# Kernel optimization log

Measured on AMD Instinct MI355X. Metric: run time of the kernel, lower is better.

Reference implementation:

```python
import jax, jax.numpy as jnp
from jax import lax
import numpy as np

D_MODEL = 1024
BATCH = 8
SEQ = 2048
DEPTH = 4

GRID_W = 64
CTX_LEN = 256
N_MOD = 6
MLA_H = 4
MLA_NOPE = 64
MLA_ROPE = 32
MLA_V = 64
MLA_Q_LORA = 256
MLA_KV_LORA = 128
Q_BLOCK = 128
ROPE_THETA = 10000.0
NA_H = 4
NA_D = 64
NA_W = NA_H * NA_D
NA_ROWS = 8
NA_COLS = 16
DN_H = 4
DN_D = 128
DN_W = DN_H * DN_D
DN_CONV = 5
DN_CHUNK = 64
DN_PROJ = 4 * DN_W + 4 * DN_H
IN_W = MLA_Q_LORA + MLA_KV_LORA + MLA_ROPE + 3 * NA_W + DN_PROJ
MIX_W = MLA_H * MLA_V + NA_W + DN_W
FFN_HIDDEN = -(-8 * D_MODEL // (3 * 256)) * 256
EPS = 1e-6


def rms_norm(x, g):
    xf = x.astype(jnp.float32)
    y = xf * lax.rsqrt(jnp.mean(xf * xf, axis=-1, keepdims=True) + EPS)
    return (y * g.astype(jnp.float32)).astype(x.dtype)


def l2_norm(x):
    xf = x.astype(jnp.float32)
    return xf * lax.rsqrt(jnp.sum(xf * xf, axis=-1, keepdims=True) + EPS)


def modulate(h, shift, scale):
    return h * (1 + scale) + shift


def split_in(p):
    sizes = [MLA_Q_LORA, MLA_KV_LORA, MLA_ROPE, NA_W, NA_W, NA_W, DN_PROJ]
    offs = [int(o) for o in np.cumsum(sizes)[:-1]]
    return jnp.split(p, offs, axis=-1)


def axial_rope_tables(n_tok):
    t = jnp.arange(n_tok)
    pos = jnp.stack([t // GRID_W, t % GRID_W], axis=-1).astype(jnp.float32)
    n_freq = MLA_ROPE // 4
    inv = jnp.power(ROPE_THETA, -jnp.arange(n_freq, dtype=jnp.float32) / n_freq)
    ang = pos[:, :, None] * inv
    return jnp.cos(ang), jnp.sin(ang)


def apply_axial_rope(x, cos, sin):
    B, T, H, R = x.shape
    xa = x.astype(jnp.float32).reshape(B, T, H, 2, 2, R // 4)
    x1, x2 = xa[..., 0, :], xa[..., 1, :]
    c, s = cos[None, :, None], sin[None, :, None]
    y = jnp.stack([x1 * c - x2 * s, x1 * s + x2 * c], axis=-2)
    return y.reshape(B, T, H, R).astype(x.dtype)


def softmax_attention(q, k, v, scale):
    s = jnp.einsum('bqhd,bkhd->bhqk', q, k).astype(jnp.float32) * scale
    p = jax.nn.softmax(s, axis=-1).astype(v.dtype)
    return jnp.einsum('bhqk,bkhd->bqhd', p, v)


def blocked_attention(q, k, v, scale):
    B, T, H, d = q.shape
    nb = T // Q_BLOCK
    qb = q.reshape(B, nb, Q_BLOCK, H, d).transpose(1, 0, 2, 3, 4)
    out = lax.map(lambda blk: softmax_attention(blk, k, v, scale), qb)
    return out.transpose(1, 0, 2, 3, 4).reshape(B, T, H, v.shape[-1])


def mla_mixer(q_c, kv_c, k_pe, cq_c, ckv_c, ck_pe, g_q, g_kv, w_q_up, w_kv_up, cos, sin, need_ctx):
    B, T, _ = q_c.shape
    scale = (MLA_NOPE + MLA_ROPE) ** -0.5

    def q_heads(qc):
        return (rms_norm(qc, g_q) @ w_q_up).reshape(qc.shape[0], qc.shape[1], MLA_H, MLA_NOPE + MLA_ROPE)

    def kv_heads(kvc, pe):
        kv = (rms_norm(kvc, g_kv) @ w_kv_up).reshape(kvc.shape[0], kvc.shape[1], MLA_H, MLA_NOPE + MLA_V)
        pe = jnp.broadcast_to(pe, kv.shape[:3] + (MLA_ROPE,))
        return jnp.concatenate([kv[..., :MLA_NOPE], pe], axis=-1), kv[..., MLA_NOPE:]

    q = q_heads(q_c)
    q = jnp.concatenate([q[..., :MLA_NOPE], apply_axial_rope(q[..., MLA_NOPE:], cos, sin)], axis=-1)
    k, v = kv_heads(kv_c, apply_axial_rope(k_pe[:, :, None, :], cos, sin))
    ck, cv = kv_heads(ckv_c, ck_pe[:, :, None, :])
    keys = jnp.concatenate([ck, k], axis=1)
    vals = jnp.concatenate([cv, v], axis=1)
    out = blocked_attention(q, keys, vals, scale).reshape(B, T, MLA_H * MLA_V)
    if not need_ctx:
        return out, None
    cq = q_heads(cq_c)
    c_out = softmax_attention(cq, ck, cv, scale).reshape(cq.shape[0], cq.shape[1], MLA_H * MLA_V)
    return out, c_out


def na_mixer(q, k, v, cq, ck, cv, rel_bias, need_ctx):
    B, T, _ = q.shape
    rows = T // GRID_W
    kh = min(NA_ROWS, rows)
    heads = lambda t: t.reshape(t.shape[0], t.shape[1], NA_H, NA_D)
    q, k, v, cq, ck, cv = heads(q), heads(k), heads(v), heads(cq), heads(ck), heads(cv)
    grid = lambda t: t.reshape(B, rows, GRID_W, NA_H, NA_D)
    qg, kg, vg = grid(q), grid(k), grid(v)
    r = jnp.arange(rows)
    row_idx = jnp.clip(r - kh // 2, 0, rows - kh)[:, None] + jnp.arange(kh)[None, :]
    kb, vb = kg[:, row_idx], vg[:, row_idx]
    col = jnp.arange(GRID_W)
    col_start = jnp.clip(col - NA_COLS // 2, 0, GRID_W - NA_COLS)
    col_ok = (col[None, :] >= col_start[:, None]) & (col[None, :] < col_start[:, None] + NA_COLS)
    dr_i = row_idx - r[:, None] + NA_ROWS - 1
    dc_i = jnp.clip(col[None, :] - col[:, None] + NA_COLS - 1, 0, 2 * NA_COLS - 2)
    bias = rel_bias[:, dr_i[:, None, :, None], dc_i[None, :, None, :]].astype(jnp.float32)
    scale = NA_D ** -0.5
    s_loc = jnp.einsum('brqhd,brjkhd->bhrqjk', qg, kb).astype(jnp.float32) * scale + bias
    s_loc = jnp.where(col_ok[:, None, :], s_loc, -jnp.inf).reshape(B, NA_H, rows, GRID_W, kh * GRID_W)
    s_ctx = jnp.einsum('brqhd,bchd->bhrqc', qg, ck).astype(jnp.float32) * scale
    p = jax.nn.softmax(jnp.concatenate([s_loc, s_ctx], axis=-1), axis=-1).astype(v.dtype)
    p_loc = p[..., :kh * GRID_W].reshape(B, NA_H, rows, GRID_W, kh, GRID_W)
    p_ctx = p[..., kh * GRID_W:]
    o = (jnp.einsum('bhrqjk,brjkhd->brqhd', p_loc, vb)
         + jnp.einsum('bhrqc,bchd->brqhd', p_ctx, cv)).reshape(B, T, NA_W)
    if not need_ctx:
        return o, None
    c_out = softmax_attention(cq, ck, cv, scale).reshape(cq.shape[0], cq.shape[1], NA_W)
    return o, c_out


def centred_depthwise_conv(x, w):
    K = w.shape[0]
    return lax.conv_general_dilated(x, w[:, None, :], window_strides=(1,), padding=[(K // 2, K // 2)],
                                    dimension_numbers=('NWC', 'WIO', 'NWC'), feature_group_count=x.shape[-1])


def chunk_gated_delta_rule(q, k, v, g, beta, state, with_out):
    f32 = jnp.float32
    B, T, H, dk = q.shape
    dv = v.shape[-1]
    N = T // DN_CHUNK

    def blocks(t):
        t = t.astype(f32).reshape((B, N, DN_CHUNK, H) + t.shape[3:])
        return jnp.moveaxis(t, 3, 1)

    q = blocks(q) * dk ** -0.5
    k, v, g, beta = blocks(k), blocks(v), blocks(g), blocks(beta)
    gc = jnp.cumsum(g, axis=-1)
    idx = jnp.arange(DN_CHUNK)
    lower = idx[:, None] >= idx[None, :]
    strict = idx[:, None] > idx[None, :]
    decay = jnp.exp(jnp.where(lower, gc[..., :, None] - gc[..., None, :], -jnp.inf))
    kb = k * beta[..., None]
    L = jnp.where(strict, jnp.einsum('bhnid,bhnjd->bhnij', kb, k) * decay, 0.0)
    eye = jnp.eye(DN_CHUNK, dtype=f32)
    tinv = lax.linalg.triangular_solve(L + eye, jnp.broadcast_to(eye, L.shape), left_side=True,
                                       lower=True, unit_diagonal=True)
    u = tinv @ (v * beta[..., None])
    w = tinv @ (kb * jnp.exp(gc)[..., None])
    k_tail = k * jnp.exp(gc[..., -1:] - gc)[..., None]
    g_last = jnp.exp(gc[..., -1])
    mv = lambda t: jnp.moveaxis(t, 2, 0)
    xs = (mv(u), mv(w), mv(k_tail), mv(g_last))
    if with_out:
        q_dec = q * jnp.exp(gc)[..., None]
        a_intra = jnp.einsum('bhnid,bhnjd->bhnij', q, k) * decay
        xs = xs + (mv(q_dec), mv(a_intra))

    def step(S, xn):
        v_new = xn[0] - xn[1] @ S
        S_new = S * xn[3][..., None, None] + jnp.swapaxes(xn[2], -1, -2) @ v_new
        if with_out:
            return S_new, xn[4] @ S + xn[5] @ v_new
        return S_new, None

    S, o = lax.scan(step, state.astype(f32), xs)
    if with_out:
        o = o.transpose(1, 0, 3, 2, 4).reshape(B, T, H, dv)
    return o, S


def gated_deltanet_mixer(p, pc, conv_w, a_log, dt_bias, g_out, need_ctx):
    def prep(t):
        B, T, _ = t.shape
        qkv = jax.nn.silu(centred_depthwise_conv(t[..., :3 * DN_W], conv_w))
        q, k, v = [s.reshape(B, T, DN_H, DN_D) for s in jnp.split(qkv, 3, axis=-1)]
        a = t[..., 4 * DN_W:4 * DN_W + 2 * DN_H].reshape(B, T, 2, DN_H).astype(jnp.float32)
        b = t[..., 4 * DN_W + 2 * DN_H:].reshape(B, T, 2, DN_H).astype(jnp.float32)
        g = -jnp.exp(a_log.astype(jnp.float32)) * jax.nn.softplus(a + dt_bias.astype(jnp.float32))
        return l2_norm(q), l2_norm(k), v, g, jax.nn.sigmoid(b)

    def direction(seq, d):
        q, k, v, g, beta = seq
        f = (lambda t: jnp.flip(t, axis=1)) if d == 1 else (lambda t: t)
        return f(q), f(k), f(v), f(g[:, :, d]), f(beta[:, :, d])

    lat, cseq = prep(p), prep(pc)
    B = p.shape[0]
    o_lat, o_ctx = 0.0, 0.0
    for d in range(2):
        s0 = jnp.zeros((B, DN_H, DN_D, DN_D), jnp.float32)
        oc, s_ctx = chunk_gated_delta_rule(*direction(cseq, d), s0, need_ctx)
        ol, _ = chunk_gated_delta_rule(*direction(lat, d), s_ctx, True)
        o_lat = o_lat + (jnp.flip(ol, axis=1) if d == 1 else ol)
        if need_ctx:
            o_ctx = o_ctx + (jnp.flip(oc, axis=1) if d == 1 else oc)

    def out_gate(o, t):
        z = t[..., 3 * DN_W:4 * DN_W].reshape(o.shape).astype(jnp.float32)
        return (rms_norm(o, g_out) * jax.nn.silu(z)).reshape(o.shape[0], o.shape[1], DN_W).astype(t.dtype)

    return out_gate(o_lat, p), (out_gate(o_ctx, pc) if need_ctx else None)


def swiglu(h, w_gate, w_up, w_down):
    return (jax.nn.silu(h @ w_gate) * (h @ w_up)) @ w_down


def setup_inputs(seed: int = 0) -> dict:
    key = jax.random.key(seed)
    ks = jax.random.split(key, 24)
    nrm = lambda k, shape, s: jax.random.normal(k, shape, jnp.float32) * s
    gain = lambda k, shape: 1.0 + 0.1 * jax.random.normal(k, shape, jnp.float32)
    dt = jnp.exp(jax.random.uniform(ks[15], (DEPTH, 2, DN_H), jnp.float32, np.log(1e-3), np.log(1e-1)))
    return {
        "x": nrm(ks[0], (BATCH, SEQ, D_MODEL), 1.0),
        "c": nrm(ks[1], (BATCH, D_MODEL), 1.0),
        "ctx": nrm(ks[2], (BATCH, CTX_LEN, D_MODEL), 1.0),
        "c_ctx": nrm(ks[3], (D_MODEL,), 1.0),
        "w_ada": nrm(ks[4], (DEPTH, D_MODEL, N_MOD * D_MODEL), 0.5 * D_MODEL ** -0.5),
        "b_ada": nrm(ks[5], (DEPTH, N_MOD * D_MODEL), 0.01),
        "g_mix": gain(ks[6], (DEPTH, D_MODEL)),
        "w_in": nrm(ks[7], (DEPTH, D_MODEL, IN_W), D_MODEL ** -0.5),
# ... rest of the reference not shown
```

## Files before the change

### kernel.hip

```cpp
#include <hip/hip_runtime.h>
#include <hip/hip_bf16.h>
#include <hip/hip_cooperative_groups.h>
#include <cstdio>
namespace cg = cooperative_groups;

#define DEVI __device__ __forceinline__
typedef unsigned short bf16_t;
typedef short bf16x8 __attribute__((ext_vector_type(8)));
typedef float f32x16 __attribute__((ext_vector_type(16)));

constexpr int M_LAT = 16384, M_CTX = 2048, M_ALL = 18432;
constexpr int DM = 1024, INW = 3248, INWP = 3328, FFN = 2816;
constexpr int C_MQ = 0, C_MKV = 256, C_MPE = 384, C_NQ = 416, C_NK = 672, C_NV = 928, C_DN = 1184;
constexpr int C_DZ = C_DN + 1536, C_DA = C_DN + 2048;

constexpr size_t OFF_WIN = 0;
constexpr size_t OFF_WOUT = OFF_WIN + (size_t)INWP * 1024 * 2;
constexpr size_t OFF_WGU = OFF_WOUT + (size_t)1024 * 1024 * 2;
constexpr size_t OFF_WDN = OFF_WGU + (size_t)2 * FFN * 1024 * 2;
constexpr size_t OFF_WQUP = OFF_WDN + (size_t)1024 * FFN * 2;
constexpr size_t OFF_WKVUP = OFF_WQUP + (size_t)384 * 256 * 2;
constexpr size_t OFF_MOD = OFF_WKVUP + (size_t)512 * 128 * 2;
constexpr size_t OFF_ROPE = OFF_MOD + (size_t)4 * 9 * 6144 * 4;
constexpr size_t OFF_X = OFF_ROPE + (size_t)2048 * 16 * 2 * 4;
// ... 332 lines not shown
    const int n8 = K / 16;
    const uint4* ap = (const uint4*)(A + (size_t)(m0 + row) * lda + hf * (K / 2));
    float ss = 0.f;
    for (int i = 0; i < n8; ++i) {
      uint4 u = ap[i];
      float a0 = bflo(u.x), a1 = bfhi(u.x), a2 = bflo(u.y), a3 = bfhi(u.y), a4 = bflo(u.z), a5 = bfhi(u.z),
            a6 = bflo(u.w), a7 = bfhi(u.w);
      ss += a0 * a0 + a1 * a1 + a2 * a2 + a3 * a3 + a4 * a4 + a5 * a5 + a6 * a6 + a7 * a7;
    }
    ss += __shfl_xor(ss, 1);
    if (hf == 0) rsv[row] = rsqrtf(ss / (float)K + 1e-6f);
  }
  const bf16_t* Ap = A + (size_t)(m0 + lr) * lda + lc;
  const bf16_t* Bp = BT + (size_t)(n0 + lr) * K + lc;
  uint4 ra0, ra1, ra2, ra3, rb0, rb1, rb2, rb3;
#define G_LOAD()                                  \
  ra0 = *(const uint4*)(Ap);                      \
  ra1 = *(const uint4*)(Ap + (size_t)32 * lda);   \
  ra2 = *(const uint4*)(Ap + (size_t)64 * lda);   \
  ra3 = *(const uint4*)(Ap + (size_t)96 * lda);   \
  rb0 = *(const uint4*)(Bp);                      \
  rb1 = *(const uint4*)(Bp + (size_t)32 * K);     \
  rb2 = *(const uint4*)(Bp + (size_t)64 * K);     \
  rb3 = *(const uint4*)(Bp + (size_t)96 * K);
#define S_WRITE(ST)                                                   \
  {                                                                   \
    bf16_t* wa = sbase + (ST) * STAGE + lr * 72 + lc;                 \
    bf16_t* wb = wa + 128 * 72;                                       \
    *(uint4*)(wa) = ra0;                                              \
    *(uint4*)(wa + 32 * 72) = ra1;                                    \
    *(uint4*)(wa + 64 * 72) = ra2;                                    \
    *(uint4*)(wa + 96 * 72) = ra3;                                    \
    *(uint4*)(wb) = rb0;                                              \
    *(uint4*)(wb + 32 * 72) = rb1;                                    \
    *(uint4*)(wb + 64 * 72) = rb2;                                    \
    *(uint4*)(wb + 96 * 72) = rb3;                                    \
  }
  const int nk = K / 64;
  G_LOAD()
  S_WRITE(0)
  if (nk > 1) {
    Ap += 64;
    Bp += 64;
    G_LOAD()
  }
  f32x16 acc[2][2];
#pragma unroll
  for (int i = 0; i < 2; ++i)
#pragma unroll
    for (int j = 0; j < 2; ++j)
#pragma unroll
      for (int r = 0; r < 16; ++r) acc[i][j][r] = 0.f;
  __syncthreads();
  for (int kt = 0; kt < nk; ++kt) {
    const int cur = kt & 1;
    const bf16_t* pa = sbase + cur * STAGE + (wm * 64 + (lane & 31)) * 72 + (lane >> 5) * 8;
    const bf16_t* pb = sbase + cur * STAGE + 128 * 72 + (wn * 64 + (lane & 31)) * 72 + (lane >> 5) * 8;
    bf16x8 fa00 = *(const bf16x8*)(pa), fa01 = *(const bf16x8*)(pa + 32 * 72);
    bf16x8 fb00 = *(const bf16x8*)(pb), fb01 = *(const bf16x8*)(pb + 32 * 72);
    bf16x8 fa10 = *(const bf16x8*)(pa + 16), fa11 = *(const bf16x8*)(pa + 32 * 72 + 16);
    bf16x8 fb10 = *(const bf16x8*)(pb + 16), fb11 = *(const bf16x8*)(pb + 32 * 72 + 16);
    bf16x8 fa20 = *(const bf16x8*)(pa + 32), fa21 = *(const bf16x8*)(pa + 32 * 72 + 32);
    bf16x8 fb20 = *(const bf16x8*)(pb + 32), fb21 = *(const bf16x8*)(pb + 32 * 72 + 32);
    bf16x8 fa30 = *(const bf16x8*)(pa + 48), fa31 = *(const bf16x8*)(pa + 32 * 72 + 48);
    bf16x8 fb30 = *(const bf16x8*)(pb + 48), fb31 = *(const bf16x8*)(pb + 32 * 72 + 48);
    __builtin_amdgcn_sched_barrier(0);
    __builtin_amdgcn_s_setprio(1);
#define MM4(A0, A1, B0, B1)                                                           \
  acc[0][0] = __builtin_amdgcn_mfma_f32_32x32x16_bf16(A0, B0, acc[0][0], 0, 0, 0);    \
  acc[0][1] = __builtin_amdgcn_mfma_f32_32x32x16_bf16(A0, B1, acc[0][1], 0, 0, 0);    \
  acc[1][0] = __builtin_amdgcn_mfma_f32_32x32x16_bf16(A1, B0, acc[1][0], 0, 0, 0);    \
  acc[1][1] = __builtin_amdgcn_mfma_f32_32x32x16_bf16(A1, B1, acc[1][1], 0, 0, 0);
    MM4(fa00, fa01, fb00, fb01)
    MM4(fa10, fa11, fb10, fb11)
    MM4(fa20, fa21, fb20, fb21)
    MM4(fa30, fa31, fb30, fb31)
#undef MM4
    __builtin_amdgcn_s_setprio(0);
    __builtin_amdgcn_sched_barrier(0);
    if (kt + 1 < nk) {
      S_WRITE(cur ^ 1)
      if (kt + 2 < nk) {
        Ap += 64;
        Bp += 64;
        G_LOAD()
      }
    }
    __syncthreads();
  }
#undef G_LOAD
#undef S_WRITE
  const int ci = lane & 31;
  const int rbase = m0 + wm * 64 + 4 * (lane >> 5);
  const int cbase = n0 + wn * 64;
  if (EPI == EPI_P) {
    bf16_t* P = (bf16_t*)(p.ws + OFF_P);
    float* AB = (float*)(p.ws + OFF_AB);
    bf16_t* sO = (bf16_t*)smem;
#pragma unroll
    for (int mt = 0; mt < 2; ++mt)
#pragma unroll
      for (int nt = 0; nt < 2; ++nt)
#pragma unroll
        for (int r = 0; r < 16; ++r) {
          const int rl = wm * 64 + 4 * (lane >> 5) + mt * 32 + (r & 3) + 8 * (r >> 2);
          const int cl = wn * 64 + nt * 32 + ci;
          const float v = acc[mt][nt][r];
          sO[rl * 136 + cl] = f2bf(v);
          const int col = n0 + cl;
          if (col >= C_DA && col < C_DA + 16) AB[(size_t)(m0 + rl) * 16 + col - C_DA] = v;
        }
    __syncthreads();
#pragma unroll
    for (int e = 0; e < 8; ++e) {
      const int c = tid + 256 * e, rl = c >> 4, ch = c & 15;
      *(uint4*)(P + (size_t)(m0 + rl) * INWP + n0 + ch * 8) = *(const uint4*)(sO + rl * 136 + ch * 8);
    }
    bf16_t* NVT = (bf16_t*)(p.ws + OFF_NVT);
#pragma unroll
    for (int mt = 0; mt < 2; ++mt)
#pragma unroll
      for (int nt = 0; nt < 2; ++nt) {
        const int base = cbase + nt * 32;
        if (base >= C_NV && base < C_NV + 256) {
          const int hv = (base - C_NV) >> 6, dv = ((base - C_NV) & 63) + ci;
#pragma unroll
          for (int g = 0; g < 4; ++g) {
            const int row0 = rbase + mt * 32 + 8 * g;
            int bb, key0;
            if (row0 < M_LAT) { bb = row0 >> 11; key0 = 256 + (row0 & 2047); }
            else { bb = (row0 - M_LAT) >> 8; key0 = (row0 - M_LAT) & 255; }
            uint2 u;
            u.x = pack2(acc[mt][nt][4 * g + 0], acc[mt][nt][4 * g + 1]);
            u.y = pack2(acc[mt][nt][4 * g + 2], acc[mt][nt][4 * g + 3]);
            *(uint2*)(NVT + ((size_t)(bb * 4 + hv) * 64 + dv) * 2304 + key0) = u;
          }
        }
      }
  } else if (EPI == EPI_QUP) {
    bf16_t* QH = (bf16_t*)(p.ws + OFF_QH);
    const float* rc = (const float*)(p.ws + OFF_ROPE);
    const float* rsn = rc + 2048 * 16;
// ... 169 lines not shown
    HALF_STEP(32)
  }
#undef HALF_STEP
#undef MM8
#undef LOAD_AB
  const int ci = lane & 31;
  const int rbase = m0 + wm * 64 + 4 * (lane >> 5);
  const int cbase = n0 + wn * 128;
  if (EPI == EPI_P) {
    bf16_t* P = (bf16_t*)(p.ws + OFF_P);
    float* AB = (float*)(p.ws + OFF_AB);
    bf16_t* NVT = (bf16_t*)(p.ws + OFF_NVT);
#pragma unroll
    for (int mt = 0; mt < 2; ++mt)
#pragma unroll
      for (int nt = 0; nt < 4; ++nt) {
        const int base = cbase + nt * 32;
#pragma unroll
        for (int r = 0; r < 16; ++r) {
          int row = rbase + mt * 32 + (r & 3) + 8 * (r >> 2);
          int col = base + ci;
          float v = acc[mt][nt][r];
          P[(size_t)row * INWP + col] = f2bf(v);
          if (col >= C_DA && col < C_DA + 16) AB[(size_t)row * 16 + col - C_DA] = v;
        }
        if (base >= C_NV && base < C_NV + 256) {
          const int hv = (base - C_NV) >> 6, dv = ((base - C_NV) & 63) + ci;
#pragma unroll
          for (int g = 0; g < 4; ++g) {
            const int row0 = rbase + mt * 32 + 8 * g;
            int bb, key0;
            if (row0 < M_LAT) { bb = row0 >> 11; key0 = 256 + (row0 & 2047); }
            else { bb = (row0 - M_LAT) >> 8; key0 = (row0 - M_LAT) & 255; }
            uint2 u;
            u.x = pack2(acc[mt][nt][4 * g + 0], acc[mt][nt][4 * g + 1]);
            u.y = pack2(acc[mt][nt][4 * g + 2], acc[mt][nt][4 * g + 3]);
            *(uint2*)(NVT + ((size_t)(bb * 4 + hv) * 64 + dv) * 2304 + key0) = u;
          }
        }
      }
  } else if (EPI == EPI_GU) {
    bf16_t* ACT = (bf16_t*)(p.ws + OFF_P);
#pragma unroll
    for (int mt = 0; mt < 2; ++mt)
#pragma unroll
      for (int pr = 0; pr < 2; ++pr)
#pragma unroll
        for (int r = 0; r < 16; ++r) {
          int row = rbase + mt * 32 + (r & 3) + 8 * (r >> 2);
          float gt = acc[mt][2 * pr][r], up = acc[mt][2 * pr + 1][r];
          float a = silu_f(gt) * up;
          ACT[(size_t)row * FFN + ((cbase >> 6) + pr) * 32 + ci] = f2bf(a);
        }
  }
}

__device__ void kpe_item(const Params& p, int it) {
  const int tid = otid();
  const bf16_t* P = (const bf16_t*)(p.ws + OFF_P);
  bf16_t* KH = (bf16_t*)(p.ws + OFF_KH);
  const float* rc = (const float*)(p.ws + OFF_ROPE);
  const float* rsn = rc + 2048 * 16;
  const int row = it * 8 + (tid >> 5), i = tid & 31;
  float v = bf2f(P[(size_t)row * INWP + C_MPE + i]);
  float o = __shfl_xor(v, 8);
  if (row < M_LAT) {
    int t = row & 2047;
    int a = i >> 4, hf = (i >> 3) & 1, j = i & 7;
    float c = rc[t * 16 + a * 8 + j], s = rsn[t * 16 + a * 8 + j];
    v = hf ? (o * s + v * c) : (v * c - o * s);
  }
  bf16_t bv = f2bf(v);
  int bb, key;
  if (row < M_LAT) { bb = row >> 11; key = 256 + (row & 2047); }
  else { bb = (row - M_LAT) >> 8; key = (row - M_LAT) & 255; }
#pragma unroll
  for (int h = 0; h < 4; ++h) KH[((size_t)(bb * 4 + h) * 2304 + key) * 96 + 64 + i] = bv;
}

__device__ void dn_prep(const Params& p, int l, int it, char* smem) {
  float* buf = (float*)smem;
  float* nrm = buf + 8 * 1536;
  const int tid = otid();
  const bf16_t* P = (const bf16_t*)(p.ws + OFF_P);
  bf16_t* DQ = (bf16_t*)(p.ws + OFF_DNQKV);
  const int r0 = it * 8;
  int seq_lo, seq_hi;
  if (r0 < M_LAT) {
    seq_lo = (r0 >> 11) << 11;
    seq_hi = seq_lo + 2048;
  } else {
    int rr = r0 - M_LAT;
    seq_lo = M_LAT + ((rr >> 8) << 8);
    seq_hi = seq_lo + 256;
  }
  const float* cw = p.conv_w + (size_t)l * 5 * 1536;
  __syncthreads();
  for (int c6 = 0; c6 < 6; ++c6) {
    const int ch = c6 * 256 + tid;
    float w0 = cw[ch], w1 = cw[1536 + ch], w2 = cw[2 * 1536 + ch], w3 = cw[3 * 1536 + ch], w4 = cw[4 * 1536 + ch];
    float xw[12];
#pragma unroll
    for (int j = 0; j < 12; ++j) {
      int r = r0 - 2 + j;
      xw[j] = (r >= seq_lo && r < seq_hi) ? bf2f(P[(size_t)r * INWP + C_DN + ch]) : 0.f;
    }
// ... 307 lines not shown
      v0[r] = bf2f(sV[t0 * 136 + w * 32 + li]);
      v1[r] = bf2f(sV[(32 + t0) * 136 + w * 32 + li]);
    }
    __syncthreads();
    {
      const int i0 = tid >> 3, c8 = tid & 7;
      *(uint2*)(sT + i0 * 68 + c8 * 8) = make_uint2(tq0.x, tq0.y);
      *(uint2*)(sT + i0 * 68 + c8 * 8 + 4) = make_uint2(tq0.z, tq0.w);
      *(uint2*)(sT + (i0 + 32) * 68 + c8 * 8) = make_uint2(tq1.x, tq1.y);
      *(uint2*)(sT + (i0 + 32) * 68 + c8 * 8 + 4) = make_uint2(tq1.z, tq1.w);
    }
    {
      const int mi = w >> 1, ni = w & 1;
      f32x16 a;
#pragma unroll
      for (int r = 0; r < 16; ++r) a[r] = 0.f;
      if (!(mi == 0 && ni == 1)) {
#pragma unroll
        for (int ks = 0; ks < 8; ++ks) {
          bf16x8 qa = *(const bf16x8*)(sQ + (mi * 32 + li) * 136 + ks * 16 + hh * 8);
          bf16x8 kb = *(const bf16x8*)(sK + (ni * 32 + li) * 136 + ks * 16 + hh * 8);
          a = __builtin_amdgcn_mfma_f32_32x32x16_bf16(qa, kb, a, 0, 0, 0);
        }
      }
#pragma unroll
      for (int r = 0; r < 16; ++r) {
        const int i = mi * 32 + rowmap(r, hh), j = ni * 32 + li;
        float val = (i >= j) ? a[r] * qscale * __expf(sg[i] - sg[j]) : 0.f;
        sA[i * 68 + j] = f2bf(val);
      }
    }
    __syncthreads();
    f32x16 ks0, ks1;
#pragma unroll
    for (int r = 0; r < 16; ++r) { ks0[r] = 0.f; ks1[r] = 0.f; }
    {
      const bf16_t* ka = sK + li * 136 + 4 * hh;
#define K_STEP(OFFS, SX, SS)                                                                           \
  {                                                                                                    \
    bf16x8 sb = pack8(SX, SS);                                                                         \
    ks0 = __builtin_amdgcn_mfma_f32_32x32x16_bf16(ld_perm(ka + (OFFS)), sb, ks0, 0, 0, 0);             \
    ks1 = __builtin_amdgcn_mfma_f32_32x32x16_bf16(ld_perm(ka + 32 * 136 + (OFFS)), sb, ks1, 0, 0, 0);  \
  }
      K_STEP(0, S0, 0) K_STEP(16, S0, 1) K_STEP(32, S1, 0) K_STEP(48, S1, 1)
      K_STEP(64, S2, 0) K_STEP(80, S2, 1) K_STEP(96, S3, 0) K_STEP(112, S3, 1)
#undef K_STEP
    }
#pragma unroll
    for (int r = 0; r < 16; ++r) {
      const int t0 = rowmap(r, hh), t1 = 32 + t0;
      v0[r] = sbt[t0] * (v0[r] - seg[t0] * ks0[r]);
      v1[r] = sbt[t1] * (v1[r] - seg[t1] * ks1[r]);
    }
    __builtin_amdgcn_sched_barrier(0);
    bf16x8 rb00 = pack8(v0, 0), rb01 = pack8(v0, 1), rb10 = pack8(v1, 0), rb11 = pack8(v1, 1);
    f32x16 n0, n1;
#pragma unroll
    for (int r = 0; r < 16; ++r) { n0[r] = 0.f; n1[r] = 0.f; }
    {
      const bf16_t* ta = sT + li * 68 + 4 * hh;
      n0 = __builtin_amdgcn_mfma_f32_32x32x16_bf16(ld_perm(ta + 0), rb00, n0, 0, 0, 0);
      n0 = __builtin_amdgcn_mfma_f32_32x32x16_bf16(ld_perm(ta + 16), rb01, n0, 0, 0, 0);
      const bf16_t* tb = ta + 32 * 68;
      n1 = __builtin_amdgcn_mfma_f32_32x32x16_bf16(ld_perm(tb + 0), rb00, n1, 0, 0, 0);
      n1 = __builtin_amdgcn_mfma_f32_32x32x16_bf16(ld_perm(tb + 16), rb01, n1, 0, 0, 0);
      n1 = __builtin_amdgcn_mfma_f32_32x32x16_bf16(ld_perm(tb + 32), rb10, n1, 0, 0, 0);
      n1 = __builtin_amdgcn_mfma_f32_32x32x16_bf16(ld_perm(tb + 48), rb11, n1, 0, 0, 0);
    }
    __builtin_amdgcn_sched_barrier(0);
    f32x16 o0, o1;
#pragma unroll
    for (int r = 0; r < 16; ++r) { o0[r] = 0.f; o1[r] = 0.f; }
    {
      const bf16_t* qa = sQ + li * 136 + 4 * hh;
#define Q_STEP(OFFS, SX, SS)                                                                           \
  {                                                                                                    \
    bf16x8 sb = pack8(SX, SS);                                                                         \
    o0 = __builtin_amdgcn_mfma_f32_32x32x16_bf16(ld_perm(qa + (OFFS)), sb, o0, 0, 0, 0);               \
    o1 = __builtin_amdgcn_mfma_f32_32x32x16_bf16(ld_perm(qa + 32 * 136 + (OFFS)), sb, o1, 0, 0, 0);    \
  }
      Q_STEP(0, S0, 0) Q_STEP(16, S0, 1) Q_STEP(32, S1, 0) Q_STEP(48, S1, 1)
      Q_STEP(64, S2, 0) Q_STEP(80, S2, 1) Q_STEP(96, S3, 0) Q_STEP(112, S3, 1)
#undef Q_STEP
    }
#pragma unroll
    for (int r = 0; r < 16; ++r) {
      const int t0 = rowmap(r, hh), t1 = 32 + t0;
      o0[r] *= seg[t0] * qscale;
      o1[r] *= seg[t1] * qscale;
    }
    {
      bf16x8 nb00 = pack8(n0, 0), nb01 = pack8(n0, 1), nb10 = pack8(n1, 0), nb11 = pack8(n1, 1);
      const bf16_t* aa = sA + li * 68 + 4 * hh;
      o0 = __builtin_amdgcn_mfma_f32_32x32x16_bf16(ld_perm(aa + 0), nb00, o0, 0, 0, 0);
      o0 = __builtin_amdgcn_mfma_f32_32x32x16_bf16(ld_perm(aa + 16), nb01, o0, 0, 0, 0);
      const bf16_t* ab = aa + 32 * 68;
      o1 = __builtin_amdgcn_mfma_f32_32x32x16_bf16(ld_perm(ab + 0), nb00, o1, 0, 0, 0);
      o1 = __builtin_amdgcn_mfma_f32_32x32x16_bf16(ld_perm(ab + 16), nb01, o1, 0, 0, 0);
      o1 = __builtin_amdgcn_mfma_f32_32x32x16_bf16(ld_perm(ab + 32), nb10, o1, 0, 0, 0);
      o1 = __builtin_amdgcn_mfma_f32_32x32x16_bf16(ld_perm(ab + 48), nb11, o1, 0, 0, 0);
    }
    __syncthreads();
#pragma unroll
    for (int r = 0; r < 16; ++r) {
      const int t0 = rowmap(r, hh);
      sQ[t0 * 136 + w * 32 + li] = f2bf(o0[r]);
      sQ[(32 + t0) * 136 + w * 32 + li] = f2bf(o1[r]);
    }
#pragma unroll
    for (int r = 0; r < 16; ++r) {
      const int t0 = rowmap(r, hh), t1 = 32 + t0;
      n0[r] *= sdt[t0];
      n1[r] *= sdt[t1];
    }
    {
      bf16x8 nb00 = pack8(n0, 0), nb01 = pack8(n0, 1), nb10 = pack8(n1, 0), nb11 = pack8(n1, 1);
      const float eg63 = seg[63];
#pragma unroll
      for (int r = 0; r < 16; ++r) { S0[r] *= eg63; S1[r] *= eg63; S2[r] *= eg63; S3[r] *= eg63; }
      __builtin_amdgcn_sched_barrier(0);
      SCAN_LOADS(min(n + 1, 35))
      __builtin_amdgcn_sched_barrier(0);
      const bf16_t* kt = sKT + li * 68 + 4 * hh;
#define S_UPD(SX, DKT)                                                                                   \
  SX = __builtin_amdgcn_mfma_f32_32x32x16_bf16(ld_perm(kt + (DKT) * 32 * 68 + 0), nb00, SX, 0, 0, 0);    \
  SX = __builtin_amdgcn_mfma_f32_32x32x16_bf16(ld_perm(kt + (DKT) * 32 * 68 + 16), nb01, SX, 0, 0, 0);   \
  SX = __builtin_amdgcn_mfma_f32_32x32x16_bf16(ld_perm(kt + (DKT) * 32 * 68 + 32), nb10, SX, 0, 0, 0);   \
  SX = __builtin_amdgcn_mfma_f32_32x32x16_bf16(ld_perm(kt + (DKT) * 32 * 68 + 48), nb11, SX, 0, 0, 0);
      S_UPD(S0, 0) S_UPD(S1, 1) S_UPD(S2, 2) S_UPD(S3, 3)
#undef S_UPD
    }
    __syncthreads();
    {
      bf16_t* obase = d ? (Pw + C_DN + h * 128) : (MIX + 512 + h * 128);
      const int ostride = d ? INWP : 1024;
#pragma unroll
      for (int e = 0; e < 4; ++e) {
        const int idx = tid + 256 * e, tok = idx >> 4, c8 = idx & 15;
        const int row = rstart + rsign * tok;
        *(uint4*)(obase + (size_t)row * ostride + c8 * 8) = *(const uint4*)(sQ + tok * 136 + c8 * 8);
      }
    }
  }
#undef SCAN_LOADS
#undef SCAN_ROW0
  __builtin_amdgcn_s_setprio(0);
}

__device__ void phaseC(const Params& p, int l, char* smem) {
  const int nb = gridDim.x, bid = blockIdx.x;
  const bf16_t* P = (const bf16_t*)(p.ws + OFF_P);
  constexpr int T0 = 1152, T1 = T0 + 144 * 3, T2 = T1 + 144 * 4, T3 = T2 + M_ALL / 8;
  for (int it = bid; it < T3; it += nb) {
    if (it < T0) {
      dn_chunk_prep(p, l, it, smem);
    } else if (it < T1) {
      int i = it - T0;
      if (l == 3 && i >= 128 * 3) continue;
      gemm_tile<EPI_QUP>(p, l, P + C_MQ, INWP, (const bf16_t*)(p.ws + OFF_WQUP), 256, (i / 3) * 128, (i % 3) * 128, 0,
                         smem);
    } else if (it < T2) {
      int i = it - T1;
      gemm_tile<EPI_KVUP>(p, l, P + C_MKV, INWP, (const bf16_t*)(p.ws + OFF_WKVUP), 128, (i / 4) * 128, (i % 4) * 128,
                          0, smem);
    } else {
      kpe_item(p, it - T2);
    }
  }
}

__device__ void mla_flash(const Params& p, int item, char* smem) {
  bf16_t* sK = (bf16_t*)smem;
  bf16_t* sV = sK + 64 * 104;
  const int tid = otid(), lane = tid & 63, w = tid >> 6;
  const int li = lane & 31, hh = lane >> 5;
// ... 494 lines not shown
  *(uint4*)(MIX + (size_t)row * 1024 + 512 + h * 128 + cb) = u;
}

__device__ void final_item(const Params& p, int item) {
  const int w = otid() >> 6, lane = otid() & 63;
  const int row = item * 4 + w;
  const float4* xr = (const float4*)((const float*)(p.ws + OFF_X) + (size_t)row * 1024);
  float4 v[4];
  float ss = 0.f;
#pragma unroll
  for (int i = 0; i < 4; ++i) {
    v[i] = xr[lane + 64 * i];
    ss += v[i].x * v[i].x + v[i].y * v[i].y + v[i].z * v[i].z + v[i].w * v[i].w;
  }
  ss = wave_sum(ss);
  const float r = rsqrtf(ss * (1.f / 1024.f) + 1e-6f);
  const float4* g4 = (const float4*)p.g_final;
  float4* o4 = (float4*)(p.out + (size_t)row * 1024);
#pragma unroll
  for (int i = 0; i < 4; ++i) {
    float4 gg = g4[lane + 64 * i];
    float4 y;
    y.x = v[i].x * r * gg.x; y.y = v[i].y * r * gg.y; y.z = v[i].z * r * gg.z; y.w = v[i].w * r * gg.w;
    o4[lane + 64 * i] = y;
  }
}

constexpr int N_PHASES = 1 + 9 * 4 + 1;

__global__ void __launch_bounds__(256, 2) mega(Params p) {
  __shared__ __attribute__((aligned(16))) char smem[SMEM_BYTES];
  cg::grid_group grid = cg::this_grid();
  const int nb = gridDim.x, bid = blockIdx.x;
  __shared__ uint4 xb_words;
  if (threadIdx.x == 0) xb_words = make_uint4(0u, 0u, 0u, 0u);
  __syncthreads();
  XcdBarrier xb = xcd_barrier_post((unsigned*)(p.ws + OFF_BAR), (volatile LAS unsigned*)&xb_words);
#ifdef PROBE_S
  bool again = false;
#endif
  for (int ph = p.ph_lo; ph < p.ph_hi; ++ph) {
    if (ph == 0) {
      phase0(p, smem);
    } else if (ph == N_PHASES - 1) {
      for (int it = bid; it < M_LAT / 4; it += nb) final_item(p, it);
    } else {
      const int l = (ph - 1) / 9, s = (ph - 1) % 9;
      if (s == 0) {
        phaseA(p, l, smem);
      } else if (s == 1) {
        for (int it = bid; it < 144 * 13; it += nb) {
          int mt, nt;
          tile_map(it, 13, mt, nt);
          gemm_wide<EPI_P>(p, l, (const bf16_t*)(p.ws + OFF_HM), 1024, (const bf16_t*)(p.ws + OFF_WIN), 1024,
                           mt * 128, nt * 256, 0, smem);
        }
      } else if (s == 2) {
        phaseC(p, l, smem);
      } else if (s == 3) {
        phaseD(p, l, smem);
      } else if (s == 4) {
        for (int it = bid; it < (l == 3 ? M_LAT : M_ALL) / 4; it += nb) outgate_item(p, l, it);
      } else if (s == 5) {
        const int mpx = l == 3 ? 16 : 18;
        for (int it = bid; it < 8 * mpx * 8; it += nb) {
          int mt, nt;
          tile_map(it, 8, mt, nt, mpx);
          gemm_tile<EPI_RES>(p, l, (const bf16_t*)(p.ws + OFF_HM), 1024, (const bf16_t*)(p.ws + OFF_WOUT), 1024,
                             mt * 128, nt * 128, 2, smem);
        }
      } else if (s == 6) {
        for (int it = bid; it < (l == 3 ? M_LAT : M_ALL) / 4; it += nb)
          norm_rows(p, false, (bf16_t*)(p.ws + OFF_HM), p.g_ffn + l * 1024,
                    (const float*)(p.ws + OFF_MOD) + (size_t)l * 9 * 6144, 3, 4, it);
      } else if (s == 7) {
        const int mpx = l == 3 ? 16 : 18;
        for (int it = bid; it < 8 * mpx * 22; it += nb) {
          int mt, nt;
          tile_map(it, 22, mt, nt, mpx);
          gemm_wide<EPI_GU>(p, l, (const bf16_t*)(p.ws + OFF_HM), 1024, (const bf16_t*)(p.ws + OFF_WGU), 1024,
                            mt * 128, nt * 256, 0, smem);
        }
      } else {
        const int mpx = l == 3 ? 16 : 18;
        for (int it = bid; it < 8 * mpx * 8; it += nb) {
          int mt, nt;
          tile_map(it, 8, mt, nt, mpx);
          gemm_tile<EPI_RES>(p, l, (const bf16_t*)(p.ws + OFF_P), FFN, (const bf16_t*)(p.ws + OFF_WDN), FFN,
                             mt * 128, nt * 128, 5, smem);
        }
      }
    }
#ifdef PROBE_S
    {
      const bool hit = (PROBE_S == 9) ? (ph == 0) : (ph != 0 && ph != N_PHASES - 1 && ((ph - 1) % 9) == PROBE_S);
      if (hit && !again) {
        again = true;
        if (p.use_cg) grid.sync(); else xcd_barrier(xb);
        --ph;
        continue;
      }
      again = false;
    }
#endif
    if (ph + 1 < p.ph_hi) {
      if (p.use_cg) grid.sync();
      else xcd_barrier(xb);
    }
  }
}

extern "C" void kernel_launch(void* const* d_in, const int* in_sizes, int n_in, void* d_out, int out_size, void* d_ws,
                              size_t ws_size, hipStream_t stream) {
  static int grid_blocks = 0;
  if (!grid_blocks) {
    int dev = 0, cus = 0, per_cu = 0;
    hipGetDevice(&dev);
    hipDeviceGetAttribute(&cus, hipDeviceAttributeMultiprocessorCount, dev);
    hipOccupancyMaxActiveBlocksPerMultiprocessor(&per_cu, mega, 256, 0);
    if (per_cu < 1) per_cu = 1;
    if (per_cu > 2) per_cu = 2;
    grid_blocks = cus * per_cu;
  }
  Params p{};
  const float** pp = (const float**)&p;
  for (int i = 0; i < 23; ++i) pp[i] = (const float*)d_in[i];
  p.out = (float*)d_out;
  p.ws = (char*)d_ws;
  p.ph_lo = 0;
  p.ph_hi = N_PHASES;
  p.use_cg = 0;
  p.pad0 = 0;
  hipMemsetAsync((char*)d_ws + OFF_BAR, 0, XCD_BAR_WORDS * sizeof(unsigned), stream);
  void* args[] = {&p};
// ... 12 lines not shown
```

Measured before the change: 5.143 ms.

## Add 16x16 MFMA wide GEMM for input and gate-up projections; software-pipeline fragment loads

```diff
diff --git a/kernel.hip b/kernel.hip
--- a/kernel.hip
+++ b/kernel.hip
@@ -408,31 +408,38 @@
 #pragma unroll
       for (int r = 0; r < 16; ++r) acc[i][j][r] = 0.f;
   __syncthreads();
+  const int foff = (lane & 31) * 72 + (lane >> 5) * 8;
+  const bf16_t* fa_base = sbase + wm * 64 * 72 + foff;
+  const bf16_t* fb_base = sbase + 128 * 72 + wn * 64 * 72 + foff;
+  bf16x8 xa0, xa1, xb0, xb1, ya0, ya1, yb0, yb1;
+#define FLOAD(X, ST, KS)                                                   \
+  {                                                                        \
+    const bf16_t* pa_ = fa_base + (ST) * STAGE + (KS) * 16;                \
+    const bf16_t* pb_ = fb_base + (ST) * STAGE + (KS) * 16;                \
+    X##a0 = *(const bf16x8*)(pa_);                                         \
+    X##a1 = *(const bf16x8*)(pa_ + 32 * 72);                               \
+    X##b0 = *(const bf16x8*)(pb_);                                         \
+    X##b1 = *(const bf16x8*)(pb_ + 32 * 72);                               \
+  }
+#define MM4(X)                                                                            \
+  acc[0][0] = __builtin_amdgcn_mfma_f32_32x32x16_bf16(X##a0, X##b0, acc[0][0], 0, 0, 0);  \
+  acc[0][1] = __builtin_amdgcn_mfma_f32_32x32x16_bf16(X##a0, X##b1, acc[0][1], 0, 0, 0);  \
+  acc[1][0] = __builtin_amdgcn_mfma_f32_32x32x16_bf16(X##a1, X##b0, acc[1][0], 0, 0, 0);  \
+  acc[1][1] = __builtin_amdgcn_mfma_f32_32x32x16_bf16(X##a1, X##b1, acc[1][1], 0, 0, 0);
+  FLOAD(x, 0, 0)
   for (int kt = 0; kt < nk; ++kt) {
     const int cur = kt & 1;
-    const bf16_t* pa = sbase + cur * STAGE + (wm * 64 + (lane & 31)) * 72 + (lane >> 5) * 8;
-    const bf16_t* pb = sbase + cur * STAGE + 128 * 72 + (wn * 64 + (lane & 31)) * 72 + (lane >> 5) * 8;
-    bf16x8 fa00 = *(const bf16x8*)(pa), fa01 = *(const bf16x8*)(pa + 32 * 72);
-    bf16x8 fb00 = *(const bf16x8*)(pb), fb01 = *(const bf16x8*)(pb + 32 * 72);
-    bf16x8 fa10 = *(const bf16x8*)(pa + 16), fa11 = *(const bf16x8*)(pa + 32 * 72 + 16);
-    bf16x8 fb10 = *(const bf16x8*)(pb + 16), fb11 = *(const bf16x8*)(pb + 32 * 72 + 16);
-    bf16x8 fa20 = *(const bf16x8*)(pa + 32), fa21 = *(const bf16x8*)(pa + 32 * 72 + 32);
-    bf16x8 fb20 = *(const bf16x8*)(pb + 32), fb21 = *(const bf16x8*)(pb + 32 * 72 + 32);
-    bf16x8 fa30 = *(const bf16x8*)(pa + 48), fa31 = *(const bf16x8*)(pa + 32 * 72 + 48);
-    bf16x8 fb30 = *(const bf16x8*)(pb + 48), fb31 = *(const bf16x8*)(pb + 32 * 72 + 48);
+    FLOAD(y, cur, 1)
     __builtin_amdgcn_sched_barrier(0);
-    __builtin_amdgcn_s_setprio(1);
-#define MM4(A0, A1, B0, B1)                                                           \
-  acc[0][0] = __builtin_amdgcn_mfma_f32_32x32x16_bf16(A0, B0, acc[0][0], 0, 0, 0);    \
-  acc[0][1] = __builtin_amdgcn_mfma_f32_32x32x16_bf16(A0, B1, acc[0][1], 0, 0, 0);    \
-  acc[1][0] = __builtin_amdgcn_mfma_f32_32x32x16_bf16(A1, B0, acc[1][0], 0, 0, 0);    \
-  acc[1][1] = __builtin_amdgcn_mfma_f32_32x32x16_bf16(A1, B1, acc[1][1], 0, 0, 0);
-    MM4(fa00, fa01, fb00, fb01)
-    MM4(fa10, fa11, fb10, fb11)
-    MM4(fa20, fa21, fb20, fb21)
-    MM4(fa30, fa31, fb30, fb31)
-#undef MM4
-    __builtin_amdgcn_s_setprio(0);
+    MM4(x)
+    __builtin_amdgcn_sched_barrier(0);
+    FLOAD(x, cur, 2)
+    __builtin_amdgcn_sched_barrier(0);
+    MM4(y)
+    __builtin_amdgcn_sched_barrier(0);
+    FLOAD(y, cur, 3)
+    __builtin_amdgcn_sched_barrier(0);
+    MM4(x)
     __builtin_amdgcn_sched_barrier(0);
     if (kt + 1 < nk) {
       S_WRITE(cur ^ 1)
@@ -443,7 +450,14 @@
       }
     }
     __syncthreads();
-  }
+    if (kt + 1 < nk) FLOAD(x, cur ^ 1, 0)
+    __builtin_amdgcn_sched_barrier(0);
+    MM4(y)
+    __builtin_amdgcn_sched_barrier(0);
+  }
+  __syncthreads();
+#undef FLOAD
+#undef MM4
 #undef G_LOAD
 #undef S_WRITE
   const int ci = lane & 31;
@@ -719,6 +733,133 @@
           float a = silu_f(gt) * up;
           ACT[(size_t)row * FFN + ((cbase >> 6) + pr) * 32 + ci] = f2bf(a);
         }
+  }
+}
+
+typedef float f32x4 __attribute__((ext_vector_type(4)));
+template <int EPI>
+__device__ void gemm_wide16(const Params& p, int l, const bf16_t* __restrict__ A, int lda,
+                            const bf16_t* __restrict__ BT, int K, int m0, int n0, char* smem) {
+  constexpr int RS = 80;
+  bf16_t* sA = (bf16_t*)smem;
+  bf16_t* sB = sA + 128 * RS;
+  const int tid = otid(), lane = tid & 63, w = tid >> 6, wm = w >> 1, wn = w & 1;
+  const int lr = tid >> 3, lc = (tid & 7) * 8;
+  const int l15 = lane & 15, lq = lane >> 4;
+  const bf16_t* Ap = A + (size_t)(m0 + lr) * lda + lc;
+  const bf16_t* Bp = BT + (size_t)(n0 + lr) * K + lc;
+  uint4 ra0, ra1, ra2, ra3, rb0, rb1, rb2, rb3, rb4, rb5, rb6, rb7;
+#define LOAD_AB()                                   \
+  ra0 = *(const uint4*)(Ap);                        \
+  ra1 = *(const uint4*)(Ap + (size_t)32 * lda);     \
+  ra2 = *(const uint4*)(Ap + (size_t)64 * lda);     \
+  ra3 = *(const uint4*)(Ap + (size_t)96 * lda);     \
+  rb0 = *(const uint4*)(Bp);                        \
+  rb1 = *(const uint4*)(Bp + (size_t)32 * K);       \
+  rb2 = *(const uint4*)(Bp + (size_t)64 * K);       \
+  rb3 = *(const uint4*)(Bp + (size_t)96 * K);       \
+  rb4 = *(const uint4*)(Bp + (size_t)128 * K);      \
+  rb5 = *(const uint4*)(Bp + (size_t)160 * K);      \
+  rb6 = *(const uint4*)(Bp + (size_t)192 * K);      \
+  rb7 = *(const uint4*)(Bp + (size_t)224 * K);
+  __syncthreads();
+  LOAD_AB()
+  f32x4 acc[4][8];
+#pragma unroll
+  for (int i = 0; i < 4; ++i)
+#pragma unroll
+    for (int j = 0; j < 8; ++j)
+#pragma unroll
+      for (int r = 0; r < 4; ++r) acc[i][j][r] = 0.f;
+  const int nk = K / 64;
+  const bf16_t* pa = sA + (wm * 64 + l15) * RS + lq * 8;
+  const bf16_t* pb = sB + (wn * 128 + l15) * RS + lq * 8;
+  for (int kt = 0; kt < nk; ++kt) {
+    __syncthreads();
+    *(uint4*)(sA + (lr + 0) * RS + lc) = ra0;
+    *(uint4*)(sA + (lr + 32) * RS + lc) = ra1;
+    *(uint4*)(sA + (lr + 64) * RS + lc) = ra2;
+    *(uint4*)(sA + (lr + 96) * RS + lc) = ra3;
+    *(uint4*)(sB + (lr + 0) * RS + lc) = rb0;
+    *(uint4*)(sB + (lr + 32) * RS + lc) = rb1;
+    *(uint4*)(sB + (lr + 64) * RS + lc) = rb2;
+    *(uint4*)(sB + (lr + 96) * RS + lc) = rb3;
+    *(uint4*)(sB + (lr + 128) * RS + lc) = rb4;
+    *(uint4*)(sB + (lr + 160) * RS + lc) = rb5;
+    *(uint4*)(sB + (lr + 192) * RS + lc) = rb6;
+    *(uint4*)(sB + (lr + 224) * RS + lc) = rb7;
+    __syncthreads();
+    if (kt + 1 < nk) {
+      Ap += 64;
+      Bp += 64;
+      LOAD_AB()
+    }
+    __builtin_amdgcn_sched_barrier(0);
+#pragma unroll
+    for (int ks = 0; ks < 2; ++ks) {
+      bf16x8 fa[4];
+#pragma unroll
+      for (int i = 0; i < 4; ++i) fa[i] = *(const bf16x8*)(pa + i * 16 * RS + ks * 32);
+#pragma unroll
+      for (int jh = 0; jh < 2; ++jh) {
+        bf16x8 fb[4];
+#pragma unroll
+        for (int j = 0; j < 4; ++j) fb[j] = *(const bf16x8*)(pb + (jh * 4 + j) * 16 * RS + ks * 32);
+        __builtin_amdgcn_s_setprio(1);
+#pragma unroll
+        for (int j = 0; j < 4; ++j)
+#pragma unroll
+          for (int i = 0; i < 4; ++i)
+            acc[i][jh * 4 + j] = __builtin_amdgcn_mfma_f32_16x16x32_bf16(fa[i], fb[j], acc[i][jh * 4 + j], 0, 0, 0);
+        __builtin_amdgcn_s_setprio(0);
+      }
+    }
+  }
+#undef LOAD_AB
+  const int rbase = m0 + wm * 64 + lq * 4;
+  const int cbase = n0 + wn * 128;
+  if (EPI == EPI_P) {
+    bf16_t* P = (bf16_t*)(p.ws + OFF_P);
+    float* AB = (float*)(p.ws + OFF_AB);
+    bf16_t* NVT = (bf16_t*)(p.ws + OFF_NVT);
+#pragma unroll
+    for (int nt = 0; nt < 8; ++nt) {
+      const int base = cbase + nt * 16;
+#pragma unroll
+      for (int mt = 0; mt < 4; ++mt) {
+        const int row0 = rbase + mt * 16;
+#pragma unroll
+        for (int r = 0; r < 4; ++r) P[(size_t)(row0 + r) * INWP + base + l15] = f2bf(acc[mt][nt][r]);
+        if (base == C_DA) {
+#pragma unroll
+          for (int r = 0; r < 4; ++r) AB[(size_t)(row0 + r) * 16 + l15] = acc[mt][nt][r];
+        }
+        if (base >= C_NV && base < C_NV + 256) {
+          const int hv = (base - C_NV) >> 6, dv = ((base - C_NV) & 63) + l15;
+          int bb, key0;
+          if (row0 < M_LAT) { bb = row0 >> 11; key0 = 256 + (row0 & 2047); }
+          else { bb = (row0 - M_LAT) >> 8; key0 = (row0 - M_LAT) & 255; }
+          uint2 u;
+          u.x = pack2(acc[mt][nt][0], acc[mt][nt][1]);
+          u.y = pack2(acc[mt][nt][2], acc[mt][nt][3]);
+          *(uint2*)(NVT + ((size_t)(bb * 4 + hv) * 64 + dv) * 2304 + key0) = u;
+        }
+      }
+    }
+  } else if (EPI == EPI_GU) {
+    bf16_t* ACT = (bf16_t*)(p.ws + OFF_P);
+#pragma unroll
+    for (int pr = 0; pr < 2; ++pr)
+#pragma unroll
+      for (int hf = 0; hf < 2; ++hf)
+#pragma unroll
+        for (int mt = 0; mt < 4; ++mt)
+#pragma unroll
+          for (int r = 0; r < 4; ++r) {
+            const int row = rbase + mt * 16 + r;
+            const float gt = acc[mt][pr * 4 + hf][r], up = acc[mt][pr * 4 + 2 + hf][r];
+            ACT[(size_t)row * FFN + ((cbase >> 6) + pr) * 32 + hf * 16 + l15] = f2bf(silu_f(gt) * up);
+          }
   }
 }
 
@@ -1132,7 +1273,6 @@
       v0[r] = sbt[t0] * (v0[r] - seg[t0] * ks0[r]);
       v1[r] = sbt[t1] * (v1[r] - seg[t1] * ks1[r]);
     }
-    __builtin_amdgcn_sched_barrier(0);
     bf16x8 rb00 = pack8(v0, 0), rb01 = pack8(v0, 1), rb10 = pack8(v1, 0), rb11 = pack8(v1, 1);
     f32x16 n0, n1;
 #pragma unroll
@@ -1147,7 +1287,6 @@
       n1 = __builtin_amdgcn_mfma_f32_32x32x16_bf16(ld_perm(tb + 32), rb10, n1, 0, 0, 0);
       n1 = __builtin_amdgcn_mfma_f32_32x32x16_bf16(ld_perm(tb + 48), rb11, n1, 0, 0, 0);
     }
-    __builtin_amdgcn_sched_barrier(0);
     f32x16 o0, o1;
 #pragma unroll
     for (int r = 0; r < 16; ++r) { o0[r] = 0.f; o1[r] = 0.f; }
@@ -1198,9 +1337,7 @@
       const float eg63 = seg[63];
 #pragma unroll
       for (int r = 0; r < 16; ++r) { S0[r] *= eg63; S1[r] *= eg63; S2[r] *= eg63; S3[r] *= eg63; }
-      __builtin_amdgcn_sched_barrier(0);
       SCAN_LOADS(min(n + 1, 35))
-      __builtin_amdgcn_sched_barrier(0);
       const bf16_t* kt = sKT + li * 68 + 4 * hh;
 #define S_UPD(SX, DKT)                                                                                   \
   SX = __builtin_amdgcn_mfma_f32_32x32x16_bf16(ld_perm(kt + (DKT) * 32 * 68 + 0), nb00, SX, 0, 0, 0);    \
@@ -1801,8 +1938,8 @@
         for (int it = bid; it < 144 * 13; it += nb) {
           int mt, nt;
           tile_map(it, 13, mt, nt);
-          gemm_wide<EPI_P>(p, l, (const bf16_t*)(p.ws + OFF_HM), 1024, (const bf16_t*)(p.ws + OFF_WIN), 1024,
-                           mt * 128, nt * 256, 0, smem);
+          gemm_wide16<EPI_P>(p, l, (const bf16_t*)(p.ws + OFF_HM), 1024, (const bf16_t*)(p.ws + OFF_WIN), 1024,
+                             mt * 128, nt * 256, smem);
         }
       } else if (s == 2) {
         phaseC(p, l, smem);
@@ -1827,8 +1964,8 @@
         for (int it = bid; it < 8 * mpx * 22; it += nb) {
           int mt, nt;
           tile_map(it, 22, mt, nt, mpx);
-          gemm_wide<EPI_GU>(p, l, (const bf16_t*)(p.ws + OFF_HM), 1024, (const bf16_t*)(p.ws + OFF_WGU), 1024,
-                            mt * 128, nt * 256, 0, smem);
+          gemm_wide16<EPI_GU>(p, l, (const bf16_t*)(p.ws + OFF_HM), 1024, (const bf16_t*)(p.ws + OFF_WGU), 1024,
+                              mt * 128, nt * 256, smem);
         }
       } else {
         const int mpx = l == 3 ? 16 : 18;
```

After: 5.055 ms. About the same (-1.7%).
